# Kernel tuning notes

Hardware: AMD Instinct MI355X
Metric: run time of the kernel (lower is better)

Reference implementation:

```python
"""One inference step (DEPTH layers) of a hybrid decoder trunk with Hymba-style parallel head groups.

Each layer has two sub-layers, both adaLN-modulated by a per-sequence conditioning vector c:
  1. mixing sub-layer: RMSNorm -> adaLN shift/scale -> ONE combined input projection whose columns are
     partitioned between a GLA group (gated linear attention, 4 heads, dk=64, dv=128, low-rank rank-16 gate,
     chunked but exactly per-token causal) and a short-conv group (LFM2-style y = B * conv3(C * h), 512 channels),
     outputs concatenated -> ONE output projection -> adaLN gate -> residual add.
  2. channel sub-layer: RMSNorm -> adaLN shift/scale -> squared-ReLU MLP (4*D) -> adaLN gate -> residual add.
A final RMSNorm is applied to the residual stream.

Inputs:
  x_prompt    (BATCH, SEQ, D_MODEL)          new prompt sequences, positions 0..SEQ-1
  x_sample    (DEC_BATCH, DEC_SEQ, D_MODEL)  new tokens of running sequences, positions PAST_LEN..PAST_LEN+DEC_SEQ-1
  state_gla   (DEPTH, DEC_BATCH, GLA_HEADS, GLA_DK, GLA_DV)  GLA recurrent matrix state after PAST_LEN tokens
  state_conv  (DEPTH, DEC_BATCH, CONV_K-1, CONV_CH)           last CONV_K-1 rows of the conv input C*h
  c_prompt    (BATCH, D_MODEL), c_sample (DEC_BATCH, D_MODEL) conditioning vectors
  weights stacked over a leading DEPTH axis, plus final_g (D_MODEL,)
Returns the tuple
  (y_prompt          (BATCH, SEQ, D_MODEL),
   y_sample          (DEC_BATCH, DEC_SEQ, D_MODEL),
   new_gla_prompt    (DEPTH, BATCH, GLA_HEADS, GLA_DK, GLA_DV),
   new_conv_prompt   (DEPTH, BATCH, CONV_K-1, CONV_CH),
   new_gla_sample    (DEPTH, DEC_BATCH, GLA_HEADS, GLA_DK, GLA_DV),
   new_conv_sample   (DEPTH, DEC_BATCH, CONV_K-1, CONV_CH))
"""
import math
import jax, jax.numpy as jnp
from jax import lax
import numpy as np

D_MODEL = 1024
BATCH = 8
SEQ = 2048
DEPTH = 1
DEC_BATCH = 128
DEC_SEQ = 8

MIX_WIDTH = D_MODEL
GLA_WIDTH = MIX_WIDTH // 2
CONV_CH = MIX_WIDTH - GLA_WIDTH
GLA_HEADS = 4
GLA_DV = GLA_WIDTH // GLA_HEADS
GLA_DK = GLA_DV // 2
GLA_KW = GLA_HEADS * GLA_DK
GATE_RANK = 16
GATE_NORM = 16.0
GLA_CHUNK = 16
CONV_K = 3
D_FF = 4 * D_MODEL
N_MOD = 6
EPS = 1e-6
IN_SIZES = (GLA_KW, GLA_KW, GLA_WIDTH, GATE_RANK, GLA_WIDTH, CONV_CH, CONV_CH, CONV_CH)
D_IN_PROJ = 2 * GLA_KW + 2 * GLA_WIDTH + GATE_RANK + 3 * CONV_CH


def rmsnorm(x, g):
    xf = x.astype(jnp.float32)
    y = xf * lax.rsqrt(jnp.mean(xf * xf, axis=-1, keepdims=True) + EPS)
    return (y * g.astype(jnp.float32)).astype(x.dtype)


def gla_recurrence(q, k, v, logd, s0):
    """Exact per-token GLA recurrence S_t = diag(a_t) S_{t-1} + k_t^T v_t, o_t = q_t S_t,
    evaluated in chunks with an intra-chunk causal mask.
    q, k, logd: (b, L, h, dk); v: (b, L, h, dv); s0: (b, h, dk, dv). Returns o (b, L, h, dv), S_final."""
    b, L, h, dk = q.shape
    dv = v.shape[-1]
    c = math.gcd(L, GLA_CHUNK)
    n = L // c

    def blocks(t):
        return t.astype(jnp.float32).reshape(b, n, c, h, t.shape[-1]).transpose(1, 0, 3, 2, 4)

    mask = jnp.tril(jnp.ones((c, c), dtype=bool))

    def step(S, inp):
        qc, kc, vc, gc = inp
        cum = jnp.cumsum(gc, axis=-2)
        last = cum[..., -1:, :]
        q_in = qc * jnp.exp(cum)
        k_in = kc * jnp.exp(-cum)
        k_out = kc * jnp.exp(last - cum)
        att = jnp.where(mask, jnp.einsum('bhtd,bhsd->bhts', q_in, k_in), 0.0)
        o = jnp.einsum('bhts,bhsv->bhtv', att, vc) + jnp.einsum('bhtd,bhdv->bhtv', q_in, S)
        S = jnp.exp(last[..., 0, :])[..., None] * S + jnp.einsum('bhsd,bhsv->bhdv', k_out, vc)
        return S, o

    S, o = lax.scan(step, s0.astype(jnp.float32), (blocks(q), blocks(k), blocks(v), blocks(logd)))
    o = o.transpose(1, 0, 3, 2, 4).reshape(b, L, h, dv)
    return o, S


def mixer(h, gla_state, conv_state, w_in, w_gate_up, b_gate, gla_norm_g, w_conv, w_out):
    b, L, _ = h.shape
    proj = h @ w_in
    idx = np.cumsum(IN_SIZES)[:-1].tolist()
    q, k, v, gz, r, bg, cg, hin = jnp.split(proj, idx, axis=-1)
    logd = jax.nn.log_sigmoid((gz @ w_gate_up + b_gate).astype(jnp.float32)) / GATE_NORM
    q = q.reshape(b, L, GLA_HEADS, GLA_DK) * (GLA_DK ** -0.5)
    k = k.reshape(b, L, GLA_HEADS, GLA_DK)
    v = v.reshape(b, L, GLA_HEADS, GLA_DV)
    logd = logd.reshape(b, L, GLA_HEADS, GLA_DK)
    o, gla_new = gla_recurrence(q, k, v, logd, gla_state)
    o = rmsnorm(o.astype(h.dtype), gla_norm_g.reshape(GLA_HEADS, GLA_DV))
    o = o.reshape(b, L, GLA_WIDTH) * jax.nn.silu(r)
    u = cg * hin
    u_full = jnp.concatenate([conv_state.astype(u.dtype), u], axis=1)
    z = sum(w_conv[j] * u_full[:, j:j + L] for j in range(CONV_K))
    yc = bg * z
    conv_new = u_full[:, -(CONV_K - 1):]
    out = jnp.concatenate([o, yc], axis=-1) @ w_out
    return out, gla_new, conv_new


def layer(x, c, gla_state, conv_state, w_ada, b_ada, norm1_g, w_in, w_gate_up, b_gate, gla_norm_g,
          w_conv, w_out, norm2_g, w_up, w_down):
    mod = (jax.nn.silu(c) @ w_ada + b_ada)[:, None, :]
    sh1, sc1, g1, sh2, sc2, g2 = jnp.split(mod, N_MOD, axis=-1)
    h = rmsnorm(x, norm1_g) * (1 + sc1) + sh1
    m, gla_new, conv_new = mixer(h, gla_state, conv_state, w_in, w_gate_up, b_gate, gla_norm_g, w_conv, w_out)
    x = x + g1 * m
    h = rmsnorm(x, norm2_g) * (1 + sc2) + sh2
    f = jnp.square(jax.nn.relu(h @ w_up)) @ w_down
    x = x + g2 * f
    return x, gla_new, conv_new


def setup_inputs(seed: int = 0) -> dict:
    key = jax.random.key(seed)
    ks = jax.random.split(key, 24)
    nrm = lambda k, s, sc: jax.random.normal(k, s, jnp.float32) * sc
    return {
        "x_prompt": nrm(ks[0], (BATCH, SEQ, D_MODEL), 1.0),
        "x_sample": nrm(ks[1], (DEC_BATCH, DEC_SEQ, D_MODEL), 1.0),
        "state_gla": nrm(ks[2], (DEPTH, DEC_BATCH, GLA_HEADS, GLA_DK, GLA_DV), 0.3),
        "state_conv": nrm(ks[3], (DEPTH, DEC_BATCH, CONV_K - 1, CONV_CH), 1.0),
        "c_prompt": nrm(ks[4], (BATCH, D_MODEL), 1.0),
        "c_sample": nrm(ks[5], (DEC_BATCH, D_MODEL), 1.0),
        "w_ada": nrm(ks[6], (DEPTH, D_MODEL, N_MOD * D_MODEL), 0.5 * D_MODEL ** -0.5),
        "b_ada": nrm(ks[7], (DEPTH, N_MOD * D_MODEL), 0.02),
        "norm1_g": 1.0 + nrm(ks[8], (DEPTH, D_MODEL), 0.02),
        "w_in": nrm(ks[9], (DEPTH, D_MODEL, D_IN_PROJ), D_MODEL ** -0.5),
        "w_gate_up": nrm(ks[10], (DEPTH, GATE_RANK, GLA_KW), GATE_RANK ** -0.5),
        "b_gate": nrm(ks[11], (DEPTH, GLA_KW), 0.02),
        "gla_norm_g": 1.0 + nrm(ks[12], (DEPTH, GLA_WIDTH), 0.02),
        "w_conv": nrm(ks[13], (DEPTH, CONV_K, CONV_CH), CONV_K ** -0.5),
        "w_out": nrm(ks[14], (DEPTH, MIX_WIDTH, D_MODEL), MIX_WIDTH ** -0.5),
        "norm2_g": 1.0 + nrm(ks[15], (DEPTH, D_MODEL), 0.02),
        "w_up": nrm(ks[16], (DEPTH, D_MODEL, D_FF), D_MODEL ** -0.5),
        "w_down": nrm(ks[17], (DEPTH, D_FF, D_MODEL), D_FF ** -0.5),
        "final_g": 1.0 + nrm(ks[18], (D_MODEL,), 0.02),
    }


def reference(x_prompt, x_sample, state_gla, state_conv, c_prompt, c_sample, w_ada, b_ada, norm1_g, w_in,
              w_gate_up, b_gate, gla_norm_g, w_conv, w_out, norm2_g, w_up, w_down, final_g):
    xp, xs = x_prompt, x_sample
    bp = x_prompt.shape[0]
    gla_p, conv_p, gla_s, conv_s = [], [], [], []
    for l in range(DEPTH):
        lw = (w_ada[l], b_ada[l], norm1_g[l], w_in[l], w_gate_up[l], b_gate[l], gla_norm_g[l],
              w_conv[l], w_out[l], norm2_g[l], w_up[l], w_down[l])
        zero_gla = jnp.zeros((bp, GLA_HEADS, GLA_DK, GLA_DV), jnp.float32)
        zero_conv = jnp.zeros((bp, CONV_K - 1, CONV_CH), x_prompt.dtype)
        xp, sg, sc = layer(xp, c_prompt, zero_gla, zero_conv, *lw)
        gla_p.append(sg)
        conv_p.append(sc)
        xs, sg, sc = layer(xs, c_sample, state_gla[l], state_conv[l], *lw)
        gla_s.append(sg)
        conv_s.append(sc)
    y_prompt = rmsnorm(xp, final_g)
    y_sample = rmsnorm(xs, final_g)
    new_gla_prompt = jnp.stack(gla_p)
    new_conv_prompt = jnp.stack(conv_p)
    new_gla_sample = jnp.stack(gla_s)
    new_conv_sample = jnp.stack(conv_s)
    return (y_prompt, y_sample, new_gla_prompt, new_conv_prompt, new_gla_sample, new_conv_sample)
```

## Files before the change

kernel.hip:

```cpp
#include <hip/hip_runtime.h>
#include <hip/hip_cooperative_groups.h>
#include <cstdio>
#include <cstdint>
namespace cg = cooperative_groups;
namespace pg8 {
#define PG8_LAS __attribute__((address_space(3)))
typedef unsigned short bf16_t;
typedef short bf16x8 __attribute__((ext_vector_type(8)));
typedef float f32x4 __attribute__((ext_vector_type(4)));
typedef unsigned u32x4 __attribute__((ext_vector_type(4)));
constexpr int BM = 256, BK = 64, HALF = 128, HTB = HALF * BK * 2  , STAGE_BYTES = 8 * HTB, NXCD = 8, WGM = 8;

__host__ __device__ __forceinline__ int lds_byte(int r, int c) { const int st = (r >> 4) * 2 + (c >> 5), rr = r & 15, cc = c & 31, ob = rr * 64 + cc * 2; return st * 1024 + (ob ^ (((ob >> 9) & 1) << 5)); }
__host__ __device__ __forceinline__ void stage_rc(int b, int& R, int& C) { const int st = b / 1024, sb = b % 1024, swz = sb ^ (((sb >> 9) & 1) << 5); R = (st >> 1) * 16 + swz / 64; C = (st & 1) * 32 + (swz % 64) / 2; }
__host__ __device__ __forceinline__ int perm32(int rho) { const int n = rho >> 4, i = rho & 15; return 8 * (i >> 2) + 4 * n + (i & 3); }

struct Unit { int pm, pn, kof; };
struct Gemm { const bf16_t* A; const bf16_t* Bt; int M, N, K, ld; };

struct StaticOrder {
    int nM, nN, nwg, G, c;
    __host__ __device__ void init(int M, int N, int G_, int c_) { nM = M / BM; nN = N / BM; nwg = nM * nN; G = G_; c = c_; }
    __host__ __device__ bool next(int i, Unit& u) const {
        const long L = (long)i * G + c; if (L >= nwg) return false;
// ... 142 lines not shown
typedef unsigned u32x4 __attribute__((ext_vector_type(4)));
typedef unsigned u32x2 __attribute__((ext_vector_type(2)));

constexpr int NTHR = 512, NWAVES = 8;
constexpr int D = 1024, MP = 16384, MS = 1024, M = MP + MS, NBATCH = 136, NIN = 3328, FF = 4096, NMOD = 6144;
constexpr int SEQ = 2048, DSEQ = 8;
constexpr float EPS = 1e-6f;
constexpr size_t HM = 524288;
constexpr size_t WS_MOD = 2 * HM, WS_WIN = 10 * HM, WS_WOUT = 24 * HM, WS_WUP = 28 * HM, WS_WDN = 44 * HM, WS_HB = 60 * HM;
constexpr size_t WS_ACT = 128 * HM;
constexpr size_t WS_Q = 128 * HM, WS_K = 145 * HM, WS_V = 162 * HM, WS_R = 196 * HM, WS_BG = 230 * HM, WS_U = 264 * HM, WS_GZ = 298 * HM;
constexpr size_t WS_KOUT = 302 * HM, WS_VT = 318 * HM, WS_SLOC = 350 * HM, WS_DEC = 414 * HM, WS_SLAB = 416 * HM, WS_END = 480 * HM;
static_assert(WS_ACT + (size_t)M * FF * 2 <= 512 * HM && WS_END <= 512 * HM, "workspace map");
constexpr size_t O_Y = 0, O_NGP = (size_t)M * D, O_NCP = O_NGP + 8 * 4 * 64 * 128, O_NGS = O_NCP + 8 * 2 * 512, O_NCS = O_NGS + (size_t)128 * 4 * 64 * 128;
constexpr int LDS_BYTES = 135168, LDS_CTL_OFF = 131072;

struct Params {
    const float* in[19];
    float* out; unsigned char* ws;
    int ph_lo, ph_hi;
};

__device__ __forceinline__ float bf2f(unsigned short b) { return __uint_as_float(((unsigned)b) << 16); }
__device__ __forceinline__ unsigned pk_bf16(float lo, float hi) { return pg8::cvt_pk_bf16(lo, hi); }
__device__ __forceinline__ float wave_sum(float v) {
#pragma unroll
    for (int o = 1; o < 64; o <<= 1) v += __shfl_xor(v, o);
    return v;
}
__device__ __forceinline__ float silu_f(float x) { return x * __builtin_amdgcn_rcpf(1.0f + __expf(-x)); }
__device__ __forceinline__ float logsigmoid_f(float z) { return fminf(z, 0.f) - __logf(1.0f + __expf(-fabsf(z))); }
__device__ __forceinline__ int batch_of_row(int m) { return m < MP ? (m >> 11) : 8 + ((m - MP) >> 3); }
#define LDS_WAIT() asm volatile("s_waitcnt lgkmcnt(0)" ::: "memory")

struct EpiIn {
    static constexpr bool PERM = true, AFTER_DRAIN = false;
    bf16_t *Q, *K, *V, *R, *BG, *U; float* GZ;
    __device__ __forceinline__ void operator()(const f32x4 (&acc)[2][2][4][2], const pg8::Unit& u, int wr, int wc, int fr, int fq) const {
        const int row0 = u.pm * 256 + wr * 64 + fr, cl = wc * 32 + 8 * fq, pn = u.pn;
        if (pn < 8) {
            bf16_t* base; int ldc, colt; float sc = 1.f; bool act = false;
            if (pn == 0) { base = Q; ldc = 256; colt = 0; sc = 0.125f; }
            else if (pn == 1) { base = K; ldc = 256; colt = 0; }
            else if (pn < 4) { base = V; ldc = 512; colt = (pn - 2) * 256; }
            else if (pn < 6) { base = R; ldc = 512; colt = (pn - 4) * 256; act = true; }
            else { base = BG; ldc = 512; colt = (pn - 6) * 256; }
#pragma unroll
// ... 62 lines not shown
                        *(f32x4*)(yp + o) = b + g * acc[ai][bj][m][n]; }
                asm volatile("" ::: "memory"); }
    }
};

struct EpiSlab {
    static constexpr bool PERM = false, AFTER_DRAIN = false;
    float* S; int kslice;
    __device__ __forceinline__ void operator()(const f32x4 (&acc)[2][2][4][2], const pg8::Unit& u, int wr, int wc, int fr, int fq) const {
        const int row0 = u.pm * 256 - MP + wr * 64 + fr, col0 = u.pn * 256 + wc * 32 + 4 * fq; float* base = S + (size_t)(u.kof / kslice) * MS * D;
#pragma unroll
        for (int ai = 0; ai < 2; ++ai)
#pragma unroll
            for (int m = 0; m < 4; ++m) { float* yp = base + (size_t)(row0 + ai * 128 + m * 16) * D + col0;
#pragma unroll
                for (int bj = 0; bj < 2; ++bj)
#pragma unroll
                    for (int n = 0; n < 2; ++n) *(f32x4*)(yp + bj * 128 + n * 16) = acc[ai][bj][m][n]; }
    }
};

__device__ __forceinline__ void tr_item(const float* W, int ldn, int Kdim, int k0, int n0src, int nvalid, bf16_t* WT, int n0dst, LAS float* scr, int lane) {
    const int nn = lane & 31;
#pragma unroll 8
    for (int i = 0; i < 32; ++i) { const int kk = 2 * i + (lane >> 5); scr[kk * 33 + nn] = (nn < nvalid) ? W[(size_t)(k0 + kk) * ldn + n0src + nn] : 0.f; }
    LDS_WAIT();
    const int c = lane & 7;
#pragma unroll
    for (int j = 0; j < 4; ++j) { const int n = (lane >> 3) + 8 * j; const LAS float* s = scr + (8 * c) * 33 + n;
        u32x4 o; o.x = pk_bf16(s[0 * 33], s[1 * 33]); o.y = pk_bf16(s[2 * 33], s[3 * 33]); o.z = pk_bf16(s[4 * 33], s[5 * 33]); o.w = pk_bf16(s[6 * 33], s[7 * 33]);
        *(u32x4*)(WT + (size_t)(n0dst + n) * Kdim + k0 + 8 * c) = o; }
    LDS_WAIT();
}
__device__ __forceinline__ void win_map(int vc0, int& src, int& nvalid) {
    nvalid = 32;
    if (vc0 < 1024) src = vc0;
    else if (vc0 < 2048) src = vc0 + 16;
    else if (vc0 < 3072) { const int j = (vc0 - 2048) >> 8, w = (vc0 - 2048) & 255; src = (w < 128) ? (2064 + 128 * j + w) : (2576 + 128 * j + (w - 128)); }
    else { src = 1024 + (vc0 - 3072); nvalid = (vc0 == 3072) ? 16 : 0; if (nvalid == 0) src = 0; }
}
__device__ __forceinline__ void phase_prep(const Params& p, LAS unsigned char* lds, int tid, int wave, int lane) {
    const int G = gridDim.x;
    unsigned char* ws = p.ws;
    {
        const float* w_ada = p.in[6]; const float* b_ada = p.in[7]; float* MOD = (float*)(ws + WS_MOD);
        const int fr = lane & 15, fq = lane >> 4, ct = wave & 1, kq = wave >> 1;
        for (int it = blockIdx.x; it < 192; it += G) {
            const int n0 = it * 32;
// ... 50 lines not shown
        for (int it = gw; it < I_IN + I_OUT + I_UP + I_DN; it += NGW) {
            int r = it;
            if (r < I_IN) { const int nb = r % (NIN / 32), kb = r / (NIN / 32); int src, nv; win_map(nb * 32, src, nv);
                tr_item(p.in[9], 3088, D, kb * 64, src, nv, (bf16_t*)(ws + WS_WIN), nb * 32, scr, lane); continue; } r -= I_IN;
            if (r < I_OUT) { const int nb = r % 32, kb = r / 32; tr_item(p.in[14], D, D, kb * 64, nb * 32, 32, (bf16_t*)(ws + WS_WOUT), nb * 32, scr, lane); continue; } r -= I_OUT;
            if (r < I_UP) { const int nb = r % 128, kb = r / 128; tr_item(p.in[16], FF, D, kb * 64, nb * 32, 32, (bf16_t*)(ws + WS_WUP), nb * 32, scr, lane); continue; } r -= I_UP;
            { const int nb = r % 32, kb = r / 32; tr_item(p.in[17], D, FF, kb * 64, nb * 32, 32, (bf16_t*)(ws + WS_WDN), nb * 32, scr, lane); }
        }
    }
}

__device__ __forceinline__ void norm_mod_vals(const f32x4 (&v)[4], const float* g, const float* sc, const float* sh, bf16_t* orow, int lane) {
    float s = 0.f;
#pragma unroll
    for (int j = 0; j < 4; ++j) s += (v[j][0] * v[j][0] + v[j][1] * v[j][1]) + (v[j][2] * v[j][2] + v[j][3] * v[j][3]);
    const float rstd = 1.0f / sqrtf(wave_sum(s) * (1.f / D) + EPS);
    unsigned long long* o8 = (unsigned long long*)orow + lane;
#pragma unroll
    for (int j = 0; j < 4; ++j) { const f32x4 gg = ((const f32x4*)g)[lane + 64 * j], ss = ((const f32x4*)sc)[lane + 64 * j], hh = ((const f32x4*)sh)[lane + 64 * j];
        const f32x4 y = (v[j] * rstd * gg) * (ss + 1.0f) + hh;
        o8[64 * j] = (unsigned long long)pk_bf16(y[0], y[1]) | ((unsigned long long)pk_bf16(y[2], y[3]) << 32); }
}

template <int NS> __device__ __forceinline__ void slab_row(const float* base, const float* gate, const float* slab, int r, int lane, f32x4 (&v)[4]) {
#pragma unroll
    for (int j = 0; j < 4; ++j) { f32x4 a = ((const f32x4*)(slab + (size_t)r * D))[lane + 64 * j];
#pragma unroll
        for (int ks = 1; ks < NS; ++ks) a += ((const f32x4*)(slab + ((size_t)ks * MS + r) * D))[lane + 64 * j];
        v[j] = ((const f32x4*)base)[lane + 64 * j] + ((const f32x4*)gate)[lane + 64 * j] * a; }
}
__device__ __forceinline__ void gla_decay_item(const Params& p, int it, int lane) {
    unsigned char* ws = p.ws;
    const int b = it >> 7, h = (it >> 5) & 3, c = it & 31, m0 = b * SEQ + c * 64, col = h * 64 + lane;
    const float* GZ = (const float*)(ws + WS_GZ); bf16_t* Q = (bf16_t*)(ws + WS_Q); bf16_t* K = (bf16_t*)(ws + WS_K); bf16_t* KOUT = (bf16_t*)(ws + WS_KOUT);
    float wg[16];
#pragma unroll
    for (int r = 0; r < 16; ++r) wg[r] = p.in[10][r * 256 + col];
    const float bgt = p.in[11][col];
    float last = 0.f;
#pragma unroll 4
    for (int t = 0; t < 64; ++t) {
        const float* gz = GZ + (size_t)(m0 + t) * 16; float z = bgt;
#pragma unroll
        for (int r = 0; r < 16; ++r) z += gz[r] * wg[r];
        last += logsigmoid_f(z) * (1.0f / 16.0f);
    }
    float run = 0.f;
#pragma unroll 1
    for (int tb = 0; tb < 8; ++tb) {
        float ko[8];
#pragma unroll
        for (int j = 0; j < 8; ++j) { const int t = tb * 8 + j; const size_t o = (size_t)(m0 + t) * 256 + col;
            const float* gz = GZ + (size_t)(m0 + t) * 16; float z = bgt;
#pragma unroll
            for (int r = 0; r < 16; ++r) z += gz[r] * wg[r];
            run += logsigmoid_f(z) * (1.0f / 16.0f);
            const float q = bf2f(Q[o]), k = bf2f(K[o]);
            const float qi = q * __expf(run), ki = k * __expf(-run); ko[j] = k * __expf(last - run);
            Q[o] = (bf16_t)(pk_bf16(qi, 0.f) & 0xffffu); K[o] = (bf16_t)(pk_bf16(ki, 0.f) & 0xffffu); }
        u32x4 w; w.x = pk_bf16(ko[0], ko[1]); w.y = pk_bf16(ko[2], ko[3]); w.z = pk_bf16(ko[4], ko[5]); w.w = pk_bf16(ko[6], ko[7]);
        *(u32x4*)(KOUT + ((size_t)it * 64 + lane) * 64 + tb * 8) = w;
    }
    ((float*)(ws + WS_DEC))[(size_t)it * 64 + lane] = __expf(last);
}
__device__ __forceinline__ void gla_vt_item(const Params& p, int it2, int lane) {
    unsigned char* ws = p.ws;
    const int it = it2 >> 1, vh = it2 & 1, b = it >> 7, h = (it >> 5) & 3, c = it & 31, m0 = b * SEQ + c * 64, v = vh * 64 + lane;
    const bf16_t* V = (const bf16_t*)(ws + WS_V) + (size_t)m0 * 512 + h * 128 + v; bf16_t* VT = (bf16_t*)(ws + WS_VT) + ((size_t)it * 128 + v) * 64;
#pragma unroll
    for (int sb = 0; sb < 8; ++sb) { unsigned short e[8];
#pragma unroll
        for (int j = 0; j < 8; ++j) e[j] = V[(size_t)(sb * 8 + j) * 512];
        u32x4 w; w.x = e[0] | ((unsigned)e[1] << 16); w.y = e[2] | ((unsigned)e[3] << 16); w.z = e[4] | ((unsigned)e[5] << 16); w.w = e[6] | ((unsigned)e[7] << 16);
        *(u32x4*)(VT + sb * 8) = w; }
}
__device__ __forceinline__ void gla_sample_item(const Params& p, int its, LAS float* L, int lane) {
    unsigned char* ws = p.ws;
    const int b = its >> 2, h = its & 3, mrow = MP + b * DSEQ;
    const float* GZ = (const float*)(ws + WS_GZ); const bf16_t* Q = (const bf16_t*)(ws + WS_Q); const bf16_t* K = (const bf16_t*)(ws + WS_K);
    const bf16_t* V = (const bf16_t*)(ws + WS_V); const bf16_t* R = (const bf16_t*)(ws + WS_R); bf16_t* HB = (bf16_t*)(ws + WS_HB);
    {
        const int col = h * 64 + lane; float wg[16];
#pragma unroll
        for (int r = 0; r < 16; ++r) wg[r] = p.in[10][r * 256 + col];
        const float bgt = p.in[11][col];
#pragma unroll
// ... 58 lines not shown
#pragma unroll
        for (int j = 0; j < 8; ++j) u2[j] = prompt ? 0.f : st[(t == 1 ? 512 : 0) + j]; }
    const float* wc = p.in[13] + ch; float y[8];
#pragma unroll
    for (int j = 0; j < 8; ++j) y[j] = bg[j] * (wc[j] * u2[j] + wc[512 + j] * u1[j] + wc[1024 + j] * u0[j]);
    u32x4 o; o.x = pk_bf16(y[0], y[1]); o.y = pk_bf16(y[2], y[3]); o.z = pk_bf16(y[4], y[5]); o.w = pk_bf16(y[6], y[7]);
    *(u32x4*)(HB + (size_t)m * D + 512 + ch) = o;
    if (t == L - 1) { float* nc = p.out + (prompt ? O_NCP : O_NCS) + (size_t)b * 2 * 512 + ch;
#pragma unroll
        for (int j = 0; j < 8; ++j) { nc[j] = u1[j]; nc[512 + j] = u0[j]; } }
}
__device__ __forceinline__ void gla_sloc_item(const Params& p, int it2, int lane) {
    unsigned char* ws = p.ws;
    const int it = it2 >> 1, vh = it2 & 1, fr = lane & 15, fq = lane >> 4;
    const bf16_t* VT = (const bf16_t*)(ws + WS_VT) + ((size_t)it * 128 + vh * 64) * 64; const bf16_t* KO = (const bf16_t*)(ws + WS_KOUT) + (size_t)it * 64 * 64;
    f32x4 acc[4][4];
#pragma unroll
    for (int a = 0; a < 4; ++a)
#pragma unroll
        for (int b = 0; b < 4; ++b) acc[a][b] = (f32x4){0.f, 0.f, 0.f, 0.f};
#pragma unroll
    for (int ks = 0; ks < 2; ++ks) { bf16x8 A[4], B[4];
#pragma unroll
        for (int i = 0; i < 4; ++i) { A[i] = *(const bf16x8*)(VT + (size_t)(16 * i + fr) * 64 + 32 * ks + 8 * fq); B[i] = *(const bf16x8*)(KO + (size_t)(16 * i + fr) * 64 + 32 * ks + 8 * fq); }
#pragma unroll
        for (int a = 0; a < 4; ++a)
#pragma unroll
            for (int b = 0; b < 4; ++b) acc[a][b] = __builtin_amdgcn_mfma_f32_16x16x32_bf16(A[a], B[b], acc[a][b], 0, 0, 0); }
    float* SL = (float*)(ws + WS_SLOC) + ((size_t)it * 128 + vh * 64) * 64;
#pragma unroll
    for (int a = 0; a < 4; ++a)
#pragma unroll
        for (int b = 0; b < 4; ++b)
#pragma unroll
            for (int i = 0; i < 4; ++i) SL[(size_t)(16 * a + 4 * fq + i) * 64 + 16 * b + fr] = acc[a][b][i];
}
__device__ __forceinline__ void gla_scan(const Params& p, int tid) {
    unsigned char* ws = p.ws;
    f32x4* SL = (f32x4*)(ws + WS_SLOC); const f32x4* DEC = (const f32x4*)(ws + WS_DEC);
    for (int idx = blockIdx.x * NTHR + tid; idx < 32 * 128 * 16; idx += gridDim.x * NTHR) {
        const int bh = idx >> 11, v = (idx >> 4) & 127, d4 = idx & 15;
        f32x4 S = (f32x4){0.f, 0.f, 0.f, 0.f};
#pragma unroll 8
        for (int c = 0; c < 32; ++c) { const size_t o = ((size_t)(bh * 32 + c) * 128 + v) * 16 + d4; const f32x4 t = SL[o], dc = DEC[(size_t)(bh * 32 + c) * 16 + d4]; SL[o] = S; S = dc * S + t; }
        float* ng = p.out + O_NGP + (size_t)bh * 64 * 128 + v;
#pragma unroll
        for (int i = 0; i < 4; ++i) ng[(size_t)(4 * d4 + i) * 128] = S[i];
    }
}
__device__ __forceinline__ void gla_out_item(const Params& p, int it2, int lane) {
    unsigned char* ws = p.ws;
    const int it = it2 >> 1, th = it2 & 1, fr = lane & 15, fq = lane >> 4;
    const int b = it >> 7, h = (it >> 5) & 3, c = it & 31, m0 = b * SEQ + c * 64;
    const bf16_t* Q = (const bf16_t*)(ws + WS_Q) + (size_t)m0 * 256 + h * 64; const bf16_t* K = (const bf16_t*)(ws + WS_K) + (size_t)m0 * 256 + h * 64;
    const bf16_t* VT = (const bf16_t*)(ws + WS_VT) + (size_t)it * 128 * 64; const float* ST = (const float*)(ws + WS_SLOC) + (size_t)it * 128 * 64;
    bf16x8 Bq[2][2];
#pragma unroll
    for (int tt = 0; tt < 2; ++tt)
#pragma unroll
        for (int ks = 0; ks < 2; ++ks) Bq[tt][ks] = *(const bf16x8*)(Q + (size_t)(32 * th + 16 * tt + fr) * 256 + 32 * ks + 8 * fq);
    u32x2 P[4][2];
#pragma unroll
    for (int st = 0; st < 4; ++st) {
        if (st < 2 + 2 * th) {
            f32x4 a0 = (f32x4){0.f, 0.f, 0.f, 0.f}, a1 = a0;
#pragma unroll
            for (int ks = 0; ks < 2; ++ks) { const bf16x8 Ak = *(const bf16x8*)(K + (size_t)(16 * st + fr) * 256 + 32 * ks + 8 * fq);
                a0 = __builtin_amdgcn_mfma_f32_16x16x32_bf16(Ak, Bq[0][ks], a0, 0, 0, 0); a1 = __builtin_amdgcn_mfma_f32_16x16x32_bf16(Ak, Bq[1][ks], a1, 0, 0, 0); }
            const int t0 = 32 * th + fr, t1 = t0 + 16;
#pragma unroll
            for (int i = 0; i < 4; ++i) { const int s = 16 * st + 4 * fq + i; a0[i] = (s <= t0) ? a0[i] : 0.f; a1[i] = (s <= t1) ? a1[i] : 0.f; }
            P[st][0].x = pk_bf16(a0[0], a0[1]); P[st][0].y = pk_bf16(a0[2], a0[3]); P[st][1].x = pk_bf16(a1[0], a1[1]); P[st][1].y = pk_bf16(a1[2], a1[3]);
        } else { P[st][0] = (u32x2){0u, 0u}; P[st][1] = (u32x2){0u, 0u}; }
    }
    f32x4 acc[8][2];
#pragma unroll
    for (int vt = 0; vt < 8; ++vt) { acc[vt][0] = (f32x4){0.f, 0.f, 0.f, 0.f}; acc[vt][1] = acc[vt][0]; }
#pragma unroll
    for (int kp = 0; kp < 2; ++kp) {
        if (kp < 1 + th) {
            bf16x8 Bp[2];
#pragma unroll
            for (int tt = 0; tt < 2; ++tt) { u32x4 w; w.x = P[2 * kp][tt].x; w.y = P[2 * kp][tt].y; w.z = P[2 * kp + 1][tt].x; w.w = P[2 * kp + 1][tt].y; Bp[tt] = __builtin_bit_cast(bf16x8, w); }
#pragma unroll
            for (int vt = 0; vt < 8; ++vt) { const bf16_t* vp = VT + (size_t)(16 * vt + fr) * 64 + 32 * kp + 4 * fq;
                const u32x2 lo = *(const u32x2*)vp, hi = *(const u32x2*)(vp + 16); u32x4 w; w.x = lo.x; w.y = lo.y; w.z = hi.x; w.w = hi.y; const bf16x8 Av = __builtin_bit_cast(bf16x8, w);
                acc[vt][0] = __builtin_amdgcn_mfma_f32_16x16x32_bf16(Av, Bp[0], acc[vt][0], 0, 0, 0); acc[vt][1] = __builtin_amdgcn_mfma_f32_16x16x32_bf16(Av, Bp[1], acc[vt][1], 0, 0, 0); }
        }
    }
#pragma unroll
    for (int ks = 0; ks < 2; ++ks)
#pragma unroll
        for (int vt = 0; vt < 8; ++vt) { const float* sp = ST + (size_t)(16 * vt + fr) * 64 + 32 * ks + 8 * fq; const f32x4 s0 = *(const f32x4*)sp, s1 = *(const f32x4*)(sp + 4);
            u32x4 w; w.x = pk_bf16(s0[0], s0[1]); w.y = pk_bf16(s0[2], s0[3]); w.z = pk_bf16(s1[0], s1[1]); w.w = pk_bf16(s1[2], s1[3]); const bf16x8 As = __builtin_bit_cast(bf16x8, w);
            acc[vt][0] = __builtin_amdgcn_mfma_f32_16x16x32_bf16(As, Bq[0][ks], acc[vt][0], 0, 0, 0); acc[vt][1] = __builtin_amdgcn_mfma_f32_16x16x32_bf16(As, Bq[1][ks], acc[vt][1], 0, 0, 0); }
    const bf16_t* R = (const bf16_t*)(ws + WS_R); bf16_t* HB = (bf16_t*)(ws + WS_HB); const float* gn = p.in[12] + h * 128;
#pragma unroll
    for (int tt = 0; tt < 2; ++tt) { float ss = 0.f;
#pragma unroll
        for (int vt = 0; vt < 8; ++vt) ss += (acc[vt][tt][0] * acc[vt][tt][0] + acc[vt][tt][1] * acc[vt][tt][1]) + (acc[vt][tt][2] * acc[vt][tt][2] + acc[vt][tt][3] * acc[vt][tt][3]);
        ss += __shfl_xor(ss, 16); ss += __shfl_xor(ss, 32);
        const float rstd = 1.0f / sqrtf(ss * (1.f / 128.f) + EPS);
        const int mrow = m0 + 32 * th + 16 * tt + fr;
#pragma unroll
        for (int vt = 0; vt < 8; ++vt) { const int v = 16 * vt + 4 * fq; const f32x4 g4 = *(const f32x4*)(gn + v); const u32x2 rw = *(const u32x2*)(R + (size_t)mrow * 512 + h * 128 + v);
            const float r0 = __uint_as_float(rw.x << 16), r1 = __uint_as_float(rw.x & 0xffff0000u), r2 = __uint_as_float(rw.y << 16), r3 = __uint_as_float(rw.y & 0xffff0000u);
            const f32x4 o = acc[vt][tt] * rstd * g4;
            u32x2 w; w.x = pk_bf16(o[0] * r0, o[1] * r1); w.y = pk_bf16(o[2] * r2, o[3] * r3);
            *(u32x2*)(HB + (size_t)mrow * D + h * 128 + v) = w; }
    }
}

#define RLX_AGENT __ATOMIC_RELAXED, __HIP_MEMORY_SCOPE_AGENT
#define XB_TMO      128
#define XB_XCNT(j)  (256  + 64 * (j))
#define XB_XSUB(j)  (1280 + 64 * (j))
#define XB_XGEN(j)  (2304 + 64 * (j))
// ... 63 lines not shown

#ifndef MK_SKIP
#define MK_SKIP 0
#endif
__global__ void __launch_bounds__(NTHR, 2) mk_fwd(Params p) {
    extern __shared__ __attribute__((aligned(16))) unsigned char lds_raw[];
    LAS unsigned char* lds = (LAS unsigned char*)lds_raw;
    cg::grid_group grid = cg::this_grid();
    const int tid = threadIdx.x, lane = tid & 63, wave = __builtin_amdgcn_readfirstlane(tid >> 6);
    const int G = gridDim.x, gw = blockIdx.x * NWAVES + wave, NGW = G * NWAVES;
    unsigned char* ws = p.ws;
    float* MOD = (float*)(ws + WS_MOD); bf16_t* HB = (bf16_t*)(ws + WS_HB); float* Y = p.out + O_Y;
    const int lo = p.ph_lo, hi = p.ph_hi;
    if (tid < 64) ((LAS unsigned*)(lds + LDS_CTL_OFF))[tid] = 0u;
    __syncthreads();
    XcdBarrier bar = xcd_barrier_post((unsigned*)ws, (volatile LAS unsigned*)(lds + LDS_CTL_OFF));
    if (lo < 0) grid.sync();
#define IN(k) (lo <= (k) && (k) < hi)
#define SEAM(k) do { if (IN(k) && IN((k) + 1)) xcd_barrier(bar); } while (0)

    if (IN(0) && !(MK_SKIP & (1 << 0))) phase_prep(p, lds, tid, wave, lane);
    SEAM(0);
    if (IN(1) && !(MK_SKIP & (1 << 1))) {
        for (int m = gw; m < M; m += NGW) { const int bi = batch_of_row(m); const float* xr = m < MP ? p.in[0] + (size_t)m * D : p.in[1] + (size_t)(m - MP) * D; const float* md = MOD + (size_t)bi * NMOD;
            f32x4 v[4];
#pragma unroll
            for (int j = 0; j < 4; ++j) v[j] = ((const f32x4*)xr)[lane + 64 * j];
            norm_mod_vals(v, p.in[8], md + 1024, md, HB + (size_t)m * D, lane); }
    }
    SEAM(1);
    if (IN(2) && !(MK_SKIP & (1 << 2))) {
        pg8::Gemm g{HB, (const bf16_t*)(ws + WS_WIN), M, NIN, D, D}; pg8::StaticOrder S; S.init(M, NIN, G, (int)blockIdx.x);
        EpiIn E{(bf16_t*)(ws + WS_Q), (bf16_t*)(ws + WS_K), (bf16_t*)(ws + WS_V), (bf16_t*)(ws + WS_R), (bf16_t*)(ws + WS_BG), (bf16_t*)(ws + WS_U), (float*)(ws + WS_GZ)};
        pg8::gemm_phase<EpiIn, pg8::StaticOrder, true, true>(lds, g, S, E);
    }
    SEAM(2);
    if (IN(3) && !(MK_SKIP & (1 << 3))) {
        LAS float* L = (LAS float*)(lds + wave * 16384);
        constexpr int N_DEC = 1024, N_VT = 2048, N_SMP = 512;
        for (int it = gw; it < N_DEC + N_VT + N_SMP + M; it += NGW) {
            int r = it;
            if (r < N_DEC) { gla_decay_item(p, r, lane); continue; } r -= N_DEC;
            if (r < N_VT) { gla_vt_item(p, r, lane); continue; } r -= N_VT;
            if (r < N_SMP) { gla_sample_item(p, r, L, lane); continue; } r -= N_SMP;
            conv_row(p, r, lane);
        }
    }
    SEAM(3);
    if (IN(4) && !(MK_SKIP & (1 << 4))) { for (int it = gw; it < 2048; it += NGW) gla_sloc_item(p, it, lane); }
    SEAM(4);
    if (IN(5) && !(MK_SKIP & (1 << 5))) gla_scan(p, tid);
    SEAM(5);
    if (IN(6) && !(MK_SKIP & (1 << 6))) { for (int it = gw; it < 2048; it += NGW) gla_out_item(p, it, lane); }
    SEAM(6);
    if (IN(7) && !(MK_SKIP & (1 << 7))) {
        { pg8::Gemm g{HB, (const bf16_t*)(ws + WS_WOUT), MP, D, D, D}; pg8::StaticOrder S; S.init(MP, D, G, (int)blockIdx.x);
          EpiRes<true> E{p.in[0], p.in[1], Y, MOD + 2048};
          pg8::gemm_phase<EpiRes<true>, pg8::StaticOrder, true, true>(lds, g, S, E); }
        { pg8::Gemm g{HB, (const bf16_t*)(ws + WS_WOUT), M, D, 256, D}; pg8::SplitOrder S; S.init(MP / 256, MS / 256, D / 256, 4, 256, G, (int)blockIdx.x);
          EpiSlab E{(float*)(ws + WS_SLAB), 256};
          pg8::gemm_phase<EpiSlab, pg8::SplitOrder, true, true>(lds, g, S, E); }
    }
    SEAM(7);
    if (IN(8) && !(MK_SKIP & (1 << 8))) {
        for (int m = gw; m < M; m += NGW) { const int bi = batch_of_row(m); const float* md = MOD + (size_t)bi * NMOD;
            f32x4 v[4];
            if (m < MP) {
#pragma unroll
                for (int j = 0; j < 4; ++j) v[j] = ((const f32x4*)(Y + (size_t)m * D))[lane + 64 * j];
            } else { slab_row<4>(p.in[1] + (size_t)(m - MP) * D, md + 2048, (const float*)(ws + WS_SLAB), m - MP, lane, v);
#pragma unroll
                for (int j = 0; j < 4; ++j) ((f32x4*)(Y + (size_t)m * D))[lane + 64 * j] = v[j]; }
            norm_mod_vals(v, p.in[15], md + 4096, md + 3072, HB + (size_t)m * D, lane); }
    }
    SEAM(8);
    if (IN(9) && !(MK_SKIP & (1 << 9))) {
        pg8::Gemm g{HB, (const bf16_t*)(ws + WS_WUP), M, FF, D, D}; pg8::StaticOrder S; S.init(M, FF, G, (int)blockIdx.x);
        EpiUp E{(bf16_t*)(ws + WS_ACT)};
        pg8::gemm_phase<EpiUp, pg8::StaticOrder, true, true>(lds, g, S, E);
    }
    SEAM(9);
    if (IN(10) && !(MK_SKIP & (1 << 10))) {
        { pg8::Gemm g{(const bf16_t*)(ws + WS_ACT), (const bf16_t*)(ws + WS_WDN), MP, D, FF, FF}; pg8::StaticOrder S; S.init(MP, D, G, (int)blockIdx.x);
          EpiRes<false> E{nullptr, nullptr, Y, MOD + 5120};
          pg8::gemm_phase<EpiRes<false>, pg8::StaticOrder, true, true>(lds, g, S, E); }
        { pg8::Gemm g{(const bf16_t*)(ws + WS_ACT), (const bf16_t*)(ws + WS_WDN), M, D, 512, FF}; pg8::SplitOrder S; S.init(MP / 256, MS / 256, D / 256, 8, 512, G, (int)blockIdx.x);
          EpiSlab E{(float*)(ws + WS_SLAB), 512};
          pg8::gemm_phase<EpiSlab, pg8::SplitOrder, true, true>(lds, g, S, E); }
    }
    SEAM(10);
    if (IN(11) && !(MK_SKIP & (1 << 11))) {
        const float* fg = p.in[18];
        for (int m = gw; m < M; m += NGW) { f32x4* xr = (f32x4*)(Y + (size_t)m * D) + lane; f32x4 v[4]; float s = 0.f;
            if (m < MP) {
#pragma unroll
                for (int j = 0; j < 4; ++j) v[j] = xr[64 * j];
            } else slab_row<8>(Y + (size_t)m * D, MOD + (size_t)batch_of_row(m) * NMOD + 5120, (const float*)(ws + WS_SLAB), m - MP, lane, v);
#pragma unroll
            for (int j = 0; j < 4; ++j) s += (v[j][0] * v[j][0] + v[j][1] * v[j][1]) + (v[j][2] * v[j][2] + v[j][3] * v[j][3]);
            const float rstd = 1.0f / sqrtf(wave_sum(s) * (1.f / D) + EPS);
#pragma unroll
            for (int j = 0; j < 4; ++j) xr[64 * j] = v[j] * rstd * ((const f32x4*)fg)[lane + 64 * j]; }
    }
#undef IN
#undef SEAM
}

#ifndef MK_SPLIT

#define MK_SPLIT 0
#endif
constexpr int N_PHASES = 12;
extern "C" void kernel_launch(void* const* d_in, const int* in_sizes, int n_in, void* d_out, int out_size, void* d_ws, size_t ws_size, hipStream_t stream) {
    static int grid = 0;
    if (grid == 0) {
        int dev = 0, cus = 0, per_cu = 0;
        if (hipGetDevice(&dev) != hipSuccess || hipDeviceGetAttribute(&cus, hipDeviceAttributeMultiprocessorCount, dev) != hipSuccess) { fprintf(stderr, "kernel_launch: device query failed\n"); grid = -1; return; }
        if (hipFuncSetAttribute((const void*)mk_fwd, hipFuncAttributeMaxDynamicSharedMemorySize, LDS_BYTES) != hipSuccess) { fprintf(stderr, "kernel_launch: hipFuncSetAttribute failed\n"); grid = -1; return; }
        if (hipOccupancyMaxActiveBlocksPerMultiprocessor(&per_cu, (const void*)mk_fwd, NTHR, LDS_BYTES) != hipSuccess || per_cu < 1) { fprintf(stderr, "kernel_launch: occupancy query says %d\n", per_cu); per_cu = 1; }
        (void)hipGetLastError();
        grid = cus;
        if (n_in != 19 || ws_size < WS_END || (size_t)ws_size < WS_ACT + (size_t)M * FF * 2) { fprintf(stderr, "kernel_launch: unexpected n_in %d / ws %zu\n", n_in, ws_size); grid = -1; return; }
    }
    if (grid < 0) return;
    if (hipMemsetAsync(d_ws, 0, 16384, stream) != hipSuccess) { fprintf(stderr, "kernel_launch: memset failed\n"); return; }
// ... 13 lines not shown
```

Measured before the change: 821.4 us.

## Batch row norms, split GLA decay items, store chunk states as bf16

Several independent changes land together. The RMSNorm/adaLN phases now give each wave a contiguous block of prompt rows, with 8-row batched loads or software prefetch and the modulation vectors hoisted. The GLA decay work is split into two half-chunk items for more parallelism, at the cost of recomputing the gate prefix. Per-chunk local states are stored as bf16 instead of fp32 to halve scan and output traffic, which adds rounding error in the state recurrence. The weight transpose loads are batched into registers, and bf16 packing now uses a builtin vector conversion.

```diff
diff --git a/kernel.hip b/kernel.hip
--- a/kernel.hip
+++ b/kernel.hip
@@ -188,7 +188,9 @@
 };
 
 __device__ __forceinline__ float bf2f(unsigned short b) { return __uint_as_float(((unsigned)b) << 16); }
-__device__ __forceinline__ unsigned pk_bf16(float lo, float hi) { return pg8::cvt_pk_bf16(lo, hi); }
+typedef float f32x2_t __attribute__((ext_vector_type(2)));
+typedef __bf16 bf16x2_t __attribute__((ext_vector_type(2)));
+__device__ __forceinline__ unsigned pk_bf16(float lo, float hi) { const f32x2_t v = {lo, hi}; return __builtin_bit_cast(unsigned, __builtin_convertvector(v, bf16x2_t)); }
 __device__ __forceinline__ float wave_sum(float v) {
 #pragma unroll
     for (int o = 1; o < 64; o <<= 1) v += __shfl_xor(v, o);
@@ -297,8 +299,12 @@
 
 __device__ __forceinline__ void tr_item(const float* W, int ldn, int Kdim, int k0, int n0src, int nvalid, bf16_t* WT, int n0dst, LAS float* scr, int lane) {
     const int nn = lane & 31;
-#pragma unroll 8
-    for (int i = 0; i < 32; ++i) { const int kk = 2 * i + (lane >> 5); scr[kk * 33 + nn] = (nn < nvalid) ? W[(size_t)(k0 + kk) * ldn + n0src + nn] : 0.f; }
+    float tv[32];
+    const float* wsrc = W + (size_t)(k0 + (lane >> 5)) * ldn + n0src + nn;
+#pragma unroll
+    for (int i = 0; i < 32; ++i) tv[i] = (nn < nvalid) ? wsrc[(size_t)(2 * i) * ldn] : 0.f;
+#pragma unroll
+    for (int i = 0; i < 32; ++i) scr[(2 * i + (lane >> 5)) * 33 + nn] = tv[i];
     LDS_WAIT();
     const int c = lane & 7;
 #pragma unroll
@@ -395,6 +401,48 @@
         o8[64 * j] = (unsigned long long)pk_bf16(y[0], y[1]) | ((unsigned long long)pk_bf16(y[2], y[3]) << 32); }
 }
 
+__device__ __forceinline__ void norm_rows(const float* X, const float* g, const float* MOD, int sc_off, int sh_off, bf16_t* HBo, int gw, int NGW, int lane) {
+    if (NGW == MP / 8) {
+        const int m0 = gw * 8; const float* md = MOD + (size_t)(m0 >> 11) * NMOD; f32x4 v[8][4], ga[4], sb[4];
+#pragma unroll
+        for (int r = 0; r < 8; ++r)
+#pragma unroll
+            for (int j = 0; j < 4; ++j) v[r][j] = ((const f32x4*)(X + (size_t)(m0 + r) * D))[lane + 64 * j];
+#pragma unroll
+        for (int j = 0; j < 4; ++j) { ga[j] = ((const f32x4*)g)[lane + 64 * j] * (((const f32x4*)(md + sc_off))[lane + 64 * j] + 1.0f); sb[j] = ((const f32x4*)(md + sh_off))[lane + 64 * j]; }
+#pragma unroll
+        for (int r = 0; r < 8; ++r) { float s = 0.f;
+#pragma unroll
+            for (int j = 0; j < 4; ++j) s += (v[r][j][0] * v[r][j][0] + v[r][j][1] * v[r][j][1]) + (v[r][j][2] * v[r][j][2] + v[r][j][3] * v[r][j][3]);
+            const float rstd = 1.0f / sqrtf(wave_sum(s) * (1.f / D) + EPS);
+            unsigned long long* o8 = (unsigned long long*)(HBo + (size_t)(m0 + r) * D) + lane;
+#pragma unroll
+            for (int j = 0; j < 4; ++j) { const f32x4 y = (v[r][j] * rstd) * ga[j] + sb[j]; o8[64 * j] = (unsigned long long)pk_bf16(y[0], y[1]) | ((unsigned long long)pk_bf16(y[2], y[3]) << 32); } }
+        return;
+    }
+    const int rpw = (MP + NGW - 1) / NGW, m0 = gw * rpw, m1 = (m0 + rpw < MP) ? m0 + rpw : MP;
+    if (m0 >= m1) return;
+    f32x4 ga[4], sb[4], cur[4], nxt[4]; int cur_bi = -1;
+#pragma unroll
+    for (int j = 0; j < 4; ++j) cur[j] = ((const f32x4*)(X + (size_t)m0 * D))[lane + 64 * j];
+    for (int m = m0; m < m1; ++m) {
+        const int bi = m >> 11;
+        if (bi != cur_bi) { const float* md = MOD + (size_t)bi * NMOD; cur_bi = bi;
+#pragma unroll
+            for (int j = 0; j < 4; ++j) { ga[j] = ((const f32x4*)g)[lane + 64 * j] * (((const f32x4*)(md + sc_off))[lane + 64 * j] + 1.0f); sb[j] = ((const f32x4*)(md + sh_off))[lane + 64 * j]; } }
+        if (m + 1 < m1) {
+#pragma unroll
+            for (int j = 0; j < 4; ++j) nxt[j] = ((const f32x4*)(X + (size_t)(m + 1) * D))[lane + 64 * j]; }
+        float s = 0.f;
+#pragma unroll
+        for (int j = 0; j < 4; ++j) s += (cur[j][0] * cur[j][0] + cur[j][1] * cur[j][1]) + (cur[j][2] * cur[j][2] + cur[j][3] * cur[j][3]);
+        const float rstd = 1.0f / sqrtf(wave_sum(s) * (1.f / D) + EPS);
+        unsigned long long* o8 = (unsigned long long*)(HBo + (size_t)m * D) + lane;
+#pragma unroll
+        for (int j = 0; j < 4; ++j) { const f32x4 y = (cur[j] * rstd) * ga[j] + sb[j];
+            o8[64 * j] = (unsigned long long)pk_bf16(y[0], y[1]) | ((unsigned long long)pk_bf16(y[2], y[3]) << 32); cur[j] = nxt[j]; }
+    }
+}
 template <int NS> __device__ __forceinline__ void slab_row(const float* base, const float* gate, const float* slab, int r, int lane, f32x4 (&v)[4]) {
 #pragma unroll
     for (int j = 0; j < 4; ++j) { f32x4 a = ((const f32x4*)(slab + (size_t)r * D))[lane + 64 * j];
@@ -402,39 +450,38 @@
         for (int ks = 1; ks < NS; ++ks) a += ((const f32x4*)(slab + ((size_t)ks * MS + r) * D))[lane + 64 * j];
         v[j] = ((const f32x4*)base)[lane + 64 * j] + ((const f32x4*)gate)[lane + 64 * j] * a; }
 }
-__device__ __forceinline__ void gla_decay_item(const Params& p, int it, int lane) {
+__device__ __forceinline__ float gate_ls(const float* gz, const float (&wg)[16], float bgt) {
+    float z0 = bgt, z1 = 0.f, z2 = 0.f, z3 = 0.f;
+#pragma unroll
+    for (int r = 0; r < 4; ++r) { z0 += gz[4 * r] * wg[4 * r]; z1 += gz[4 * r + 1] * wg[4 * r + 1]; z2 += gz[4 * r + 2] * wg[4 * r + 2]; z3 += gz[4 * r + 3] * wg[4 * r + 3]; }
+    return logsigmoid_f((z0 + z1) + (z2 + z3)) * (1.0f / 16.0f);
+}
+__device__ __forceinline__ void gla_decay_item(const Params& p, int it3, int lane) {
     unsigned char* ws = p.ws;
+    const int it = it3 >> 1, half = it3 & 1;
     const int b = it >> 7, h = (it >> 5) & 3, c = it & 31, m0 = b * SEQ + c * 64, col = h * 64 + lane;
     const float* GZ = (const float*)(ws + WS_GZ); bf16_t* Q = (bf16_t*)(ws + WS_Q); bf16_t* K = (bf16_t*)(ws + WS_K); bf16_t* KOUT = (bf16_t*)(ws + WS_KOUT);
     float wg[16];
 #pragma unroll
     for (int r = 0; r < 16; ++r) wg[r] = p.in[10][r * 256 + col];
     const float bgt = p.in[11][col];
-    float last = 0.f;
+    float last = 0.f, c32 = 0.f;
 #pragma unroll 4
-    for (int t = 0; t < 64; ++t) {
-        const float* gz = GZ + (size_t)(m0 + t) * 16; float z = bgt;
-#pragma unroll
-        for (int r = 0; r < 16; ++r) z += gz[r] * wg[r];
-        last += logsigmoid_f(z) * (1.0f / 16.0f);
-    }
-    float run = 0.f;
+    for (int t = 0; t < 64; ++t) { last += gate_ls(GZ + (size_t)(m0 + t) * 16, wg, bgt); if (t == 31) c32 = last; }
+    float run = half ? c32 : 0.f;
 #pragma unroll 1
-    for (int tb = 0; tb < 8; ++tb) {
+    for (int tb = 4 * half; tb < 4 * half + 4; ++tb) {
         float ko[8];
 #pragma unroll
         for (int j = 0; j < 8; ++j) { const int t = tb * 8 + j; const size_t o = (size_t)(m0 + t) * 256 + col;
-            const float* gz = GZ + (size_t)(m0 + t) * 16; float z = bgt;
-#pragma unroll
-            for (int r = 0; r < 16; ++r) z += gz[r] * wg[r];
-            run += logsigmoid_f(z) * (1.0f / 16.0f);
+            run += gate_ls(GZ + (size_t)(m0 + t) * 16, wg, bgt);
             const float q = bf2f(Q[o]), k = bf2f(K[o]);
             const float qi = q * __expf(run), ki = k * __expf(-run); ko[j] = k * __expf(last - run);
             Q[o] = (bf16_t)(pk_bf16(qi, 0.f) & 0xffffu); K[o] = (bf16_t)(pk_bf16(ki, 0.f) & 0xffffu); }
         u32x4 w; w.x = pk_bf16(ko[0], ko[1]); w.y = pk_bf16(ko[2], ko[3]); w.z = pk_bf16(ko[4], ko[5]); w.w = pk_bf16(ko[6], ko[7]);
         *(u32x4*)(KOUT + ((size_t)it * 64 + lane) * 64 + tb * 8) = w;
     }
-    ((float*)(ws + WS_DEC))[(size_t)it * 64 + lane] = __expf(last);
+    if (half == 0) ((float*)(ws + WS_DEC))[(size_t)it * 64 + lane] = __expf(last);
 }
 __device__ __forceinline__ void gla_vt_item(const Params& p, int it2, int lane) {
     unsigned char* ws = p.ws;
@@ -539,27 +586,28 @@
 #pragma unroll
     for (int ks = 0; ks < 2; ++ks) { bf16x8 A[4], B[4];
 #pragma unroll
-        for (int i = 0; i < 4; ++i) { A[i] = *(const bf16x8*)(VT + (size_t)(16 * i + fr) * 64 + 32 * ks + 8 * fq); B[i] = *(const bf16x8*)(KO + (size_t)(16 * i + fr) * 64 + 32 * ks + 8 * fq); }
+        for (int i = 0; i < 4; ++i) { A[i] = *(const bf16x8*)(KO + (size_t)(16 * i + fr) * 64 + 32 * ks + 8 * fq); B[i] = *(const bf16x8*)(VT + (size_t)(16 * i + fr) * 64 + 32 * ks + 8 * fq); }
 #pragma unroll
         for (int a = 0; a < 4; ++a)
 #pragma unroll
             for (int b = 0; b < 4; ++b) acc[a][b] = __builtin_amdgcn_mfma_f32_16x16x32_bf16(A[a], B[b], acc[a][b], 0, 0, 0); }
-    float* SL = (float*)(ws + WS_SLOC) + ((size_t)it * 128 + vh * 64) * 64;
+    bf16_t* SL = (bf16_t*)(ws + WS_SLOC) + ((size_t)it * 128 + vh * 64) * 64;
 #pragma unroll
     for (int a = 0; a < 4; ++a)
 #pragma unroll
-        for (int b = 0; b < 4; ++b)
-#pragma unroll
-            for (int i = 0; i < 4; ++i) SL[(size_t)(16 * a + 4 * fq + i) * 64 + 16 * b + fr] = acc[a][b][i];
+        for (int b = 0; b < 4; ++b) { u32x2 w; w.x = pk_bf16(acc[a][b][0], acc[a][b][1]); w.y = pk_bf16(acc[a][b][2], acc[a][b][3]);
+            *(u32x2*)(SL + (size_t)(16 * b + fr) * 64 + 16 * a + 4 * fq) = w; }
 }
 __device__ __forceinline__ void gla_scan(const Params& p, int tid) {
     unsigned char* ws = p.ws;
-    f32x4* SL = (f32x4*)(ws + WS_SLOC); const f32x4* DEC = (const f32x4*)(ws + WS_DEC);
+    u32x2* SL = (u32x2*)(ws + WS_SLOC); const f32x4* DEC = (const f32x4*)(ws + WS_DEC);
     for (int idx = blockIdx.x * NTHR + tid; idx < 32 * 128 * 16; idx += gridDim.x * NTHR) {
         const int bh = idx >> 11, v = (idx >> 4) & 127, d4 = idx & 15;
         f32x4 S = (f32x4){0.f, 0.f, 0.f, 0.f};
 #pragma unroll 8
-        for (int c = 0; c < 32; ++c) { const size_t o = ((size_t)(bh * 32 + c) * 128 + v) * 16 + d4; const f32x4 t = SL[o], dc = DEC[(size_t)(bh * 32 + c) * 16 + d4]; SL[o] = S; S = dc * S + t; }
+        for (int c = 0; c < 32; ++c) { const size_t o = ((size_t)(bh * 32 + c) * 128 + v) * 16 + d4; const u32x2 tw = SL[o]; const f32x4 dc = DEC[(size_t)(bh * 32 + c) * 16 + d4];
+            const f32x4 t = (f32x4){__uint_as_float(tw.x << 16), __uint_as_float(tw.x & 0xffff0000u), __uint_as_float(tw.y << 16), __uint_as_float(tw.y & 0xffff0000u)};
+            u32x2 sw; sw.x = pk_bf16(S[0], S[1]); sw.y = pk_bf16(S[2], S[3]); SL[o] = sw; S = dc * S + t; }
         float* ng = p.out + O_NGP + (size_t)bh * 64 * 128 + v;
 #pragma unroll
         for (int i = 0; i < 4; ++i) ng[(size_t)(4 * d4 + i) * 128] = S[i];
@@ -570,7 +618,7 @@
     const int it = it2 >> 1, th = it2 & 1, fr = lane & 15, fq = lane >> 4;
     const int b = it >> 7, h = (it >> 5) & 3, c = it & 31, m0 = b * SEQ + c * 64;
     const bf16_t* Q = (const bf16_t*)(ws + WS_Q) + (size_t)m0 * 256 + h * 64; const bf16_t* K = (const bf16_t*)(ws + WS_K) + (size_t)m0 * 256 + h * 64;
-    const bf16_t* VT = (const bf16_t*)(ws + WS_VT) + (size_t)it * 128 * 64; const float* ST = (const float*)(ws + WS_SLOC) + (size_t)it * 128 * 64;
+    const bf16_t* VT = (const bf16_t*)(ws + WS_VT) + (size_t)it * 128 * 64; const bf16_t* ST = (const bf16_t*)(ws + WS_SLOC) + (size_t)it * 128 * 64;
     bf16x8 Bq[2][2];
 #pragma unroll
     for (int tt = 0; tt < 2; ++tt)
@@ -608,8 +656,7 @@
 #pragma unroll
     for (int ks = 0; ks < 2; ++ks)
 #pragma unroll
-        for (int vt = 0; vt < 8; ++vt) { const float* sp = ST + (size_t)(16 * vt + fr) * 64 + 32 * ks + 8 * fq; const f32x4 s0 = *(const f32x4*)sp, s1 = *(const f32x4*)(sp + 4);
-            u32x4 w; w.x = pk_bf16(s0[0], s0[1]); w.y = pk_bf16(s0[2], s0[3]); w.z = pk_bf16(s1[0], s1[1]); w.w = pk_bf16(s1[2], s1[3]); const bf16x8 As = __builtin_bit_cast(bf16x8, w);
+        for (int vt = 0; vt < 8; ++vt) { const bf16x8 As = *(const bf16x8*)(ST + (size_t)(16 * vt + fr) * 64 + 32 * ks + 8 * fq);
             acc[vt][0] = __builtin_amdgcn_mfma_f32_16x16x32_bf16(As, Bq[0][ks], acc[vt][0], 0, 0, 0); acc[vt][1] = __builtin_amdgcn_mfma_f32_16x16x32_bf16(As, Bq[1][ks], acc[vt][1], 0, 0, 0); }
     const bf16_t* R = (const bf16_t*)(ws + WS_R); bf16_t* HB = (bf16_t*)(ws + WS_HB); const float* gn = p.in[12] + h * 128;
 #pragma unroll
@@ -719,10 +766,10 @@
     if (IN(0) && !(MK_SKIP & (1 << 0))) phase_prep(p, lds, tid, wave, lane);
     SEAM(0);
     if (IN(1) && !(MK_SKIP & (1 << 1))) {
-        for (int m = gw; m < M; m += NGW) { const int bi = batch_of_row(m); const float* xr = m < MP ? p.in[0] + (size_t)m * D : p.in[1] + (size_t)(m - MP) * D; const float* md = MOD + (size_t)bi * NMOD;
-            f32x4 v[4];
-#pragma unroll
-            for (int j = 0; j < 4; ++j) v[j] = ((const f32x4*)xr)[lane + 64 * j];
+        norm_rows(p.in[0], p.in[8], MOD, 1024, 0, HB, gw, NGW, lane);
+        for (int m = MP + gw; m < M; m += NGW) { const float* md = MOD + (size_t)batch_of_row(m) * NMOD; f32x4 v[4];
+#pragma unroll
+            for (int j = 0; j < 4; ++j) v[j] = ((const f32x4*)(p.in[1] + (size_t)(m - MP) * D))[lane + 64 * j];
             norm_mod_vals(v, p.in[8], md + 1024, md, HB + (size_t)m * D, lane); }
     }
     SEAM(1);
@@ -734,7 +781,7 @@
     SEAM(2);
     if (IN(3) && !(MK_SKIP & (1 << 3))) {
         LAS float* L = (LAS float*)(lds + wave * 16384);
-        constexpr int N_DEC = 1024, N_VT = 2048, N_SMP = 512;
+        constexpr int N_DEC = 2048, N_VT = 2048, N_SMP = 512;
         for (int it = gw; it < N_DEC + N_VT + N_SMP + M; it += NGW) {
             int r = it;
             if (r < N_DEC) { gla_decay_item(p, r, lane); continue; } r -= N_DEC;
@@ -760,14 +807,11 @@
     }
     SEAM(7);
     if (IN(8) && !(MK_SKIP & (1 << 8))) {
-        for (int m = gw; m < M; m += NGW) { const int bi = batch_of_row(m); const float* md = MOD + (size_t)bi * NMOD;
-            f32x4 v[4];
-            if (m < MP) {
-#pragma unroll
-                for (int j = 0; j < 4; ++j) v[j] = ((const f32x4*)(Y + (size_t)m * D))[lane + 64 * j];
-            } else { slab_row<4>(p.in[1] + (size_t)(m - MP) * D, md + 2048, (const float*)(ws + WS_SLAB), m - MP, lane, v);
-#pragma unroll
-                for (int j = 0; j < 4; ++j) ((f32x4*)(Y + (size_t)m * D))[lane + 64 * j] = v[j]; }
+        norm_rows(Y, p.in[15], MOD, 4096, 3072, HB, gw, NGW, lane);
+        for (int m = MP + gw; m < M; m += NGW) { const float* md = MOD + (size_t)batch_of_row(m) * NMOD; f32x4 v[4];
+            slab_row<4>(p.in[1] + (size_t)(m - MP) * D, md + 2048, (const float*)(ws + WS_SLAB), m - MP, lane, v);
+#pragma unroll
+            for (int j = 0; j < 4; ++j) ((f32x4*)(Y + (size_t)m * D))[lane + 64 * j] = v[j];
             norm_mod_vals(v, p.in[15], md + 4096, md + 3072, HB + (size_t)m * D, lane); }
     }
     SEAM(8);
@@ -788,16 +832,47 @@
     SEAM(10);
     if (IN(11) && !(MK_SKIP & (1 << 11))) {
         const float* fg = p.in[18];
-        for (int m = gw; m < M; m += NGW) { f32x4* xr = (f32x4*)(Y + (size_t)m * D) + lane; f32x4 v[4]; float s = 0.f;
-            if (m < MP) {
-#pragma unroll
-                for (int j = 0; j < 4; ++j) v[j] = xr[64 * j];
-            } else slab_row<8>(Y + (size_t)m * D, MOD + (size_t)batch_of_row(m) * NMOD + 5120, (const float*)(ws + WS_SLAB), m - MP, lane, v);
+        f32x4 fg4[4];
+#pragma unroll
+        for (int j = 0; j < 4; ++j) fg4[j] = ((const f32x4*)fg)[lane + 64 * j];
+        if (NGW == MP / 8) {
+            const int m0 = gw * 8; f32x4 v[8][4];
+#pragma unroll
+            for (int r = 0; r < 8; ++r)
+#pragma unroll
+                for (int j = 0; j < 4; ++j) v[r][j] = ((const f32x4*)(Y + (size_t)(m0 + r) * D))[lane + 64 * j];
+#pragma unroll
+            for (int r = 0; r < 8; ++r) { float s = 0.f;
+#pragma unroll
+                for (int j = 0; j < 4; ++j) s += (v[r][j][0] * v[r][j][0] + v[r][j][1] * v[r][j][1]) + (v[r][j][2] * v[r][j][2] + v[r][j][3] * v[r][j][3]);
+                const float rstd = 1.0f / sqrtf(wave_sum(s) * (1.f / D) + EPS);
+#pragma unroll
+                for (int j = 0; j < 4; ++j) ((f32x4*)(Y + (size_t)(m0 + r) * D))[lane + 64 * j] = v[r][j] * rstd * fg4[j]; }
+        } else {
+            const int rpw = (MP + NGW - 1) / NGW, m0 = gw * rpw, m1 = (m0 + rpw < MP) ? m0 + rpw : MP;
+            f32x4 cur[4], nxt[4];
+            if (m0 < m1) {
+#pragma unroll
+                for (int j = 0; j < 4; ++j) cur[j] = ((const f32x4*)(Y + (size_t)m0 * D))[lane + 64 * j]; }
+            for (int m = m0; m < m1; ++m) {
+                if (m + 1 < m1) {
+#pragma unroll
+                    for (int j = 0; j < 4; ++j) nxt[j] = ((const f32x4*)(Y + (size_t)(m + 1) * D))[lane + 64 * j]; }
+                float s = 0.f;
+#pragma unroll
+                for (int j = 0; j < 4; ++j) s += (cur[j][0] * cur[j][0] + cur[j][1] * cur[j][1]) + (cur[j][2] * cur[j][2] + cur[j][3] * cur[j][3]);
+                const float rstd = 1.0f / sqrtf(wave_sum(s) * (1.f / D) + EPS);
+#pragma unroll
+                for (int j = 0; j < 4; ++j) { ((f32x4*)(Y + (size_t)m * D))[lane + 64 * j] = cur[j] * rstd * fg4[j]; cur[j] = nxt[j]; }
+            }
+        }
+        for (int m = MP + gw; m < M; m += NGW) { f32x4 v[4]; float s = 0.f;
+            slab_row<8>(Y + (size_t)m * D, MOD + (size_t)batch_of_row(m) * NMOD + 5120, (const float*)(ws + WS_SLAB), m - MP, lane, v);
 #pragma unroll
             for (int j = 0; j < 4; ++j) s += (v[j][0] * v[j][0] + v[j][1] * v[j][1]) + (v[j][2] * v[j][2] + v[j][3] * v[j][3]);
             const float rstd = 1.0f / sqrtf(wave_sum(s) * (1.f / D) + EPS);
 #pragma unroll
-            for (int j = 0; j < 4; ++j) xr[64 * j] = v[j] * rstd * ((const f32x4*)fg)[lane + 64 * j]; }
+            for (int j = 0; j < 4; ++j) ((f32x4*)(Y + (size_t)m * D))[lane + 64 * j] = v[j] * rstd * fg4[j]; }
     }
 #undef IN
 #undef SEAM
```

New measurement: 809.0 us. About the same (-1.5%).
